# Optimization experiments

Measured on AMD Instinct MI355X. Metric: run time of the kernel, lower is better.

Reference implementation:

```python
import jax
import jax.numpy as jnp
from jax import lax
import numpy as np

D_MODEL = 1024
BATCH = 32
SEQ = 2048
DEPTH = 4

GRID_W = 64
N_MIXERS = 3
HEAD_DIM = 64
D_FF = 4 * D_MODEL
D_PLE = 256
NA_HEADS = D_MODEL // HEAD_DIM
NA_KH_MAX = 8
NA_KW = 16
GQA_HEADS = D_MODEL // HEAD_DIM
GQA_KV_HEADS = GQA_HEADS // 4
GQA_GROUP = GQA_HEADS // GQA_KV_HEADS
Q_BLOCK = 128
ROPE_THETA = 10000.0
ML_HEADS = 8
ML_DV = D_MODEL // ML_HEADS
ML_DQK = ML_DV // 2
ML_CHUNK = 64
N_A = (DEPTH + N_MIXERS - 1) // N_MIXERS
N_B = (DEPTH + N_MIXERS - 2) // N_MIXERS
N_C = DEPTH // N_MIXERS
DN_ALPHA = (2 * DEPTH) ** 0.25
DN_BETA = (8 * DEPTH) ** -0.25
EPS = 1e-6


def layer_norm(x, g, b):
    xf = x.astype(jnp.float32)
    mu = jnp.mean(xf, -1, keepdims=True)
    var = jnp.mean(jnp.square(xf - mu), -1, keepdims=True)
    return ((xf - mu) * lax.rsqrt(var + EPS) * g.astype(jnp.float32) + b.astype(jnp.float32)).astype(x.dtype)


def rms_norm(x, g):
    xf = x.astype(jnp.float32)
    return xf * lax.rsqrt(jnp.mean(jnp.square(xf), -1, keepdims=True) + EPS) * g.astype(jnp.float32)


def neighborhood_attention(x, w_qkv, rpb, w_o):
    bsz, seq, _ = x.shape
    rows = seq // GRID_W
    kh = min(NA_KH_MAX, rows)
    qkv = (x @ w_qkv).reshape(bsz, rows, GRID_W, 3, NA_HEADS, HEAD_DIM)
    q = qkv[:, :, :, 0] * HEAD_DIM ** -0.5
    k = qkv[:, :, :, 1]
    v = qkv[:, :, :, 2]
    col = np.arange(GRID_W)
    c0 = np.clip(col - NA_KW // 2, 0, GRID_W - NA_KW)
    col_in = (col[None, :] >= c0[:, None]) & (col[None, :] < c0[:, None] + NA_KW)
    dc = np.clip(col[None, :] - col[:, None], 1 - NA_KW, NA_KW - 1) + NA_KW - 1

    def row_block(r):
        r0 = jnp.clip(r - kh // 2, 0, rows - kh)
        q_r = lax.dynamic_index_in_dim(q, r, axis=1, keepdims=False)
        k_b = lax.dynamic_slice_in_dim(k, r0, kh, axis=1)
        v_b = lax.dynamic_slice_in_dim(v, r0, kh, axis=1)
        s = jnp.einsum('bqhd,bakhd->bhqak', q_r, k_b, preferred_element_type=jnp.float32)
        dr = r0 + jnp.arange(kh) - r + NA_KH_MAX - 1
        bias = rpb[:, dr[None, :, None], dc[:, None, :]].astype(jnp.float32)
        s = jnp.where(col_in[:, None, :], s + bias, -jnp.inf)
        pr = jax.nn.softmax(s, axis=(-2, -1))
        return jnp.einsum('bhqak,bakhd->bqhd', pr.astype(v.dtype), v_b)

    out = lax.map(row_block, jnp.arange(rows))
    return jnp.moveaxis(out, 0, 1).reshape(bsz, seq, D_MODEL) @ w_o


def axial_rope_tables(seq):
    t = jnp.arange(seq)
    row = (t // GRID_W).astype(jnp.float32)
    col = (t % GRID_W).astype(jnp.float32)
    n_pairs = HEAD_DIM // 4
    inv = ROPE_THETA ** (-jnp.arange(n_pairs, dtype=jnp.float32) / n_pairs)
    ang = jnp.concatenate([row[:, None] * inv, col[:, None] * inv], -1)
    return jnp.cos(ang), jnp.sin(ang)


def apply_rope(x, cos, sin):
    shape = (x.shape[1],) + (1,) * (x.ndim - 3) + (cos.shape[-1],)
    c = cos.reshape(shape)
    s = sin.reshape(shape)
    x0, x1 = x[..., 0::2], x[..., 1::2]
    return jnp.stack([x0 * c - x1 * s, x0 * s + x1 * c], -1).reshape(x.shape)


def gqa_axial(x, w_qkv, q_norm, k_norm, w_o):
    bsz, seq, _ = x.shape
    kvd = GQA_KV_HEADS * HEAD_DIM
    qkv = x @ w_qkv
    q = qkv[..., :D_MODEL].reshape(bsz, seq, GQA_KV_HEADS, GQA_GROUP, HEAD_DIM)
    k = qkv[..., D_MODEL:D_MODEL + kvd].reshape(bsz, seq, GQA_KV_HEADS, HEAD_DIM)
    v = qkv[..., D_MODEL + kvd:].reshape(bsz, seq, GQA_KV_HEADS, HEAD_DIM)
    cos, sin = axial_rope_tables(seq)
    q = (apply_rope(rms_norm(q, q_norm), cos, sin) * HEAD_DIM ** -0.5).astype(x.dtype)
    k = apply_rope(rms_norm(k, k_norm), cos, sin).astype(x.dtype)
    n_blk = seq // Q_BLOCK
    qb = jnp.moveaxis(q.reshape(bsz, n_blk, Q_BLOCK, GQA_KV_HEADS, GQA_GROUP, HEAD_DIM), 1, 0)

    def block(q_blk):
        s = jnp.einsum('bqkgd,bskd->bkgqs', q_blk, k, preferred_element_type=jnp.float32)
        pr = jax.nn.softmax(s, axis=-1)
        return jnp.einsum('bkgqs,bskd->bqkgd', pr.astype(v.dtype), v)

    out = lax.map(block, qb)
    return jnp.moveaxis(out, 0, 1).reshape(bsz, seq, D_MODEL) @ w_o


def mlstm_scan(q, k, v, log_i, log_f):
    bsz, nh, seq, dqk = q.shape
    dv = v.shape[-1]
    nc, L = seq // ML_CHUNK, ML_CHUNK
    qc, kc, vc = [jnp.moveaxis(a.reshape(bsz, nh, nc, L, a.shape[-1]), 2, 0) for a in (q, k, v)]
    ic, fc = [jnp.moveaxis(a.reshape(bsz, nh, nc, L), 2, 0) for a in (log_i, log_f)]
    tri = jnp.tril(jnp.ones((L, L), bool))

    def step(carry, xs):
        C, n, m = carry
        q_, k_, v_, li, lf = xs
        b = jnp.cumsum(lf, axis=-1)
        d = jnp.where(tri, b[..., :, None] - b[..., None, :] + li[..., None, :], -jnp.inf)
        inter = b + m[..., None]
        m_t = jnp.maximum(jnp.max(d, -1), inter)
        w = jnp.exp(d - m_t[..., None])
        s_inter = jnp.exp(inter - m_t)
        qk = jnp.einsum('bhtd,bhsd->bhts', q_, k_) * w
        num = s_inter[..., None] * jnp.einsum('bhtd,bhdv->bhtv', q_, C) + jnp.einsum('bhts,bhsv->bhtv', qk, v_)
        den = s_inter * jnp.einsum('bhtd,bhd->bht', q_, n) + jnp.sum(qk, -1)
        h = num / jnp.maximum(jnp.abs(den), jnp.exp(-m_t))[..., None]
        b_last = b[..., -1]
        g = b_last[..., None] - b + li
        m_new = jnp.maximum(b_last + m, jnp.max(g, -1))
        decay = jnp.exp(b_last + m - m_new)
        wk = jnp.exp(g - m_new[..., None])[..., None] * k_
        C_new = decay[..., None, None] * C + jnp.einsum('bhsd,bhsv->bhdv', wk, v_)
        n_new = decay[..., None] * n + jnp.sum(wk, -2)
        return (C_new, n_new, m_new), h

    init = (jnp.zeros((bsz, nh, dqk, dv), jnp.float32), jnp.zeros((bsz, nh, dqk), jnp.float32),
            jnp.zeros((bsz, nh), jnp.float32))
    _, h = lax.scan(step, init, (qc, kc, vc, ic, fc))
    return jnp.moveaxis(h, 0, 2).reshape(bsz, nh, seq, dv)


def mlstm_mixer(x, w_in, b_gates, norm_g, w_o):
    bsz, seq, _ = x.shape
    qk_w = ML_HEADS * ML_DQK
    z = x @ w_in

    def heads(a, dh):
        return a.reshape(bsz, seq, ML_HEADS, dh).transpose(0, 2, 1, 3).astype(jnp.float32)

    q = heads(z[..., :qk_w], ML_DQK) * ML_DQK ** -0.5
    k = heads(z[..., qk_w:2 * qk_w], ML_DQK)
    v = heads(z[..., 2 * qk_w:2 * qk_w + D_MODEL], ML_DV)
    o = jax.nn.sigmoid(z[..., 2 * qk_w + D_MODEL:2 * qk_w + 2 * D_MODEL].astype(jnp.float32))
    gates = (z[..., 2 * qk_w + 2 * D_MODEL:].astype(jnp.float32) + b_gates.astype(jnp.float32))
    gates = gates.reshape(bsz, seq, 4, ML_HEADS).transpose(2, 0, 3, 1)
    i_fw, f_fw, i_bw, f_bw = gates[0], gates[1], gates[2], gates[3]
    h_fw = mlstm_scan(q, k, v, i_fw, jax.nn.log_sigmoid(f_fw))
    flip = lambda a: jnp.flip(a, axis=2)
    h_bw = flip(mlstm_scan(flip(q), flip(k), flip(v), flip(i_bw), flip(jax.nn.log_sigmoid(f_bw))))
    h = (h_fw + h_bw).transpose(0, 2, 1, 3)
    h = rms_norm(h, norm_g.reshape(ML_HEADS, ML_DV)).reshape(bsz, seq, D_MODEL)
    return (o * h).astype(x.dtype) @ w_o


def setup_inputs(seed: int = 0) -> dict:
    key = jax.random.key(seed)
    ks = jax.random.split(key, 24)
    f32 = jnp.float32

    def dense(k, shape, scale=1.0):
        return jax.random.normal(k, shape, f32) * (shape[-2] ** -0.5) * scale

    def gain(k, shape):
        return 1.0 + 0.02 * jax.random.normal(k, shape, f32)

    def small(k, shape):
        return 0.02 * jax.random.normal(k, shape, f32)

    x = jax.random.normal(ks[0], (BATCH, SEQ, D_MODEL), f32)
    p = jax.random.normal(ks[1], (DEPTH, BATCH, SEQ, D_PLE), f32)
    na_scale = jnp.concatenate([jnp.ones((2 * D_MODEL,), f32), jnp.full((D_MODEL,), DN_BETA, f32)])
    na_w_qkv = dense(ks[2], (N_A, D_MODEL, 3 * D_MODEL)) * na_scale
    na_rpb = small(ks[3], (N_A, NA_HEADS, 2 * NA_KH_MAX - 1, 2 * NA_KW - 1))
    na_w_o = dense(ks[4], (N_A, D_MODEL, D_MODEL), DN_BETA)
    kvd = GQA_KV_HEADS * HEAD_DIM
    gq_scale = jnp.concatenate([jnp.ones((D_MODEL + kvd,), f32), jnp.full((kvd,), DN_BETA, f32)])
    gq_w_qkv = dense(ks[5], (N_B, D_MODEL, D_MODEL + 2 * kvd)) * gq_scale
    gq_q_norm = gain(ks[6], (N_B, HEAD_DIM))
    gq_k_norm = gain(ks[7], (N_B, HEAD_DIM))
    gq_w_o = dense(ks[8], (N_B, D_MODEL, D_MODEL), DN_BETA)
    ml_cols = 2 * ML_HEADS * ML_DQK + 2 * D_MODEL + 4 * ML_HEADS
    ml_w_in = dense(ks[9], (N_C, D_MODEL, ml_cols))
    f_bias = jnp.linspace(3.0, 6.0, ML_HEADS, dtype=f32)
    zero_b = jnp.zeros((ML_HEADS,), f32)
    ml_b_gates = (0.1 * jax.random.normal(ks[10], (N_C, 4, ML_HEADS), f32)
                  + jnp.stack([zero_b, f_bias, zero_b, f_bias])).reshape(N_C, 4 * ML_HEADS)
    ml_norm_g = gain(ks[11], (N_C, D_MODEL))
    ml_w_o = dense(ks[12], (N_C, D_MODEL, D_MODEL), DN_BETA)
    ln1_g = gain(ks[13], (DEPTH, D_MODEL))
    ln1_b = small(ks[14], (DEPTH, D_MODEL))
    w_ff1 = dense(ks[15], (DEPTH, D_MODEL, D_FF))
    w_ff2 = dense(ks[16], (DEPTH, D_FF, D_MODEL), DN_BETA)
    ln2_g = gain(ks[17], (DEPTH, D_MODEL))
    ln2_b = small(ks[18], (DEPTH, D_MODEL))
    w_ple_gate = dense(ks[19], (DEPTH, D_MODEL, D_MODEL))
    w_ple_proj = dense(ks[20], (DEPTH, D_PLE, D_MODEL), DN_BETA)
    return {'x': x, 'p': p, 'na_w_qkv': na_w_qkv, 'na_rpb': na_rpb, 'na_w_o': na_w_o,
            'gq_w_qkv': gq_w_qkv, 'gq_q_norm': gq_q_norm, 'gq_k_norm': gq_k_norm, 'gq_w_o': gq_w_o,
            'ml_w_in': ml_w_in, 'ml_b_gates': ml_b_gates, 'ml_norm_g': ml_norm_g, 'ml_w_o': ml_w_o,
            'ln1_g': ln1_g, 'ln1_b': ln1_b, 'w_ff1': w_ff1, 'w_ff2': w_ff2, 'ln2_g': ln2_g, 'ln2_b': ln2_b,
            'w_ple_gate': w_ple_gate, 'w_ple_proj': w_ple_proj}


def reference(x, p, na_w_qkv, na_rpb, na_w_o, gq_w_qkv, gq_q_norm, gq_k_norm, gq_w_o,
              ml_w_in, ml_b_gates, ml_norm_g, ml_w_o, ln1_g, ln1_b, w_ff1, w_ff2, ln2_g, ln2_b,
              w_ple_gate, w_ple_proj):
    for i in range(DEPTH):
        kind, j = i % N_MIXERS, i // N_MIXERS
        if kind == 0:
            mix = neighborhood_attention(x, na_w_qkv[j], na_rpb[j], na_w_o[j])
        elif kind == 1:
            mix = gqa_axial(x, gq_w_qkv[j], gq_q_norm[j], gq_k_norm[j], gq_w_o[j])
        else:
            mix = mlstm_mixer(x, ml_w_in[j], ml_b_gates[j], ml_norm_g[j], ml_w_o[j])
        x = layer_norm(DN_ALPHA * x + mix, ln1_g[i], ln1_b[i])
        hid = jnp.square(jax.nn.relu(x @ w_ff1[i]))
        ple = jax.nn.sigmoid(x @ w_ple_gate[i]) * (p[i] @ w_ple_proj[i])
        x = layer_norm(DN_ALPHA * x + hid @ w_ff2[i] + ple, ln2_g[i], ln2_b[i])
    return x
```

## Files before the change

kernel.hip:

```cpp
#include <hip/hip_runtime.h>
#include <hip/hip_cooperative_groups.h>
#include <cstdio>
#include <cstdint>
namespace cg = cooperative_groups;
namespace pg8 {
#define PG8_LAS __attribute__((address_space(3)))
typedef unsigned short bf16_t;
typedef short bf16x8 __attribute__((ext_vector_type(8)));
typedef float f32x4 __attribute__((ext_vector_type(4)));
typedef unsigned u32x4 __attribute__((ext_vector_type(4)));
constexpr int BM = 256, BK = 64, HALF = 128, HTB = HALF * BK * 2  , STAGE_BYTES = 8 * HTB, NXCD = 8, WGM = 8;

__host__ __device__ __forceinline__ int lds_byte(int r, int c) { const int st = (r >> 4) * 2 + (c >> 5), rr = r & 15, cc = c & 31, ob = rr * 64 + cc * 2; return st * 1024 + (ob ^ (((ob >> 9) & 1) << 5)); }
__host__ __device__ __forceinline__ void stage_rc(int b, int& R, int& C) { const int st = b / 1024, sb = b % 1024, swz = sb ^ (((sb >> 9) & 1) << 5); R = (st >> 1) * 16 + swz / 64; C = (st & 1) * 32 + (swz % 64) / 2; }
__host__ __device__ __forceinline__ int perm32(int rho) { const int n = rho >> 4, i = rho & 15; return 8 * (i >> 2) + 4 * n + (i & 3); }

struct Unit { int pm, pn; };
struct Gemm { const bf16_t* A; const bf16_t* Bt; int M, N, K; };

struct StaticOrder {
    int nM, nN, nwg, G, c;
    __host__ __device__ void init(int M, int N, int G_, int c_) { nM = M / BM; nN = N / BM; nwg = nM * nN; G = G_; c = c_; }
    __host__ __device__ bool next(int i, Unit& u) const {
        const long L = (long)i * G + c; if (L >= nwg) return false;
// ... 470 lines not shown
constexpr int M = 65536, D = 1024, SEQ = 2048, NBATCH = 32, FF = 4096, DPLE = 256, DEPTH = DEPTH_;
constexpr float DN_ALPHA = 1.6817928305074290f;
constexpr float LN_EPS = 1e-6f;
constexpr size_t MiB = 1u << 20;
constexpr size_t WS_W = 2 * MiB;
constexpr size_t WS_WIN = WS_W, WS_WO = WS_W + 28 * MiB, WS_W1G = WS_W + 36 * MiB, WS_W2 = WS_W + 76 * MiB, WS_WP = WS_W + 108 * MiB;
constexpr size_t WS_XN = 114 * MiB;
constexpr size_t WS_PB = 242 * MiB;
constexpr size_t WS_GATES = 274 * MiB;
constexpr size_t WS_QKV = 282 * MiB;
constexpr size_t WS_O = 698 * MiB;
constexpr size_t WS_PP = 826 * MiB;
constexpr size_t WS_H = 282 * MiB;
constexpr size_t WS_END = 954 * MiB;
constexpr int LDS_BYTES = 163840, LDS_CTL = LDS_BYTES - 512;

#define GAS __attribute__((address_space(1)))
#define LAS __attribute__((address_space(3)))
typedef unsigned short bf16;
typedef unsigned v4u __attribute__((ext_vector_type(4)));
typedef float f32x4 __attribute__((ext_vector_type(4)));
typedef short bf16x8 __attribute__((ext_vector_type(8)));
#define LDS_WAIT() asm volatile("s_waitcnt lgkmcnt(0)" ::: "memory")
__device__ __forceinline__ unsigned f2bf(float f) { unsigned u = __builtin_bit_cast(unsigned, f); return (u + 0x7fffu + ((u >> 16) & 1u)) >> 16; }
__device__ __forceinline__ unsigned pk2(float lo, float hi) { return f2bf(lo) | (f2bf(hi) << 16); }
__device__ __forceinline__ float bf2f(unsigned short h) { return __uint_as_float(((unsigned)h) << 16); }
__device__ __forceinline__ f32x4 mfma16(bf16x8 a, bf16x8 b, f32x4 c) { return __builtin_amdgcn_mfma_f32_16x16x32_bf16(a, b, c, 0, 0, 0); }
__device__ __forceinline__ float wave_sum(float v) {
#pragma unroll
    for (int o = 1; o < 64; o <<= 1) v += __shfl_xor(v, o);
    return v;
}

struct Args { const float* in[21]; float* out; unsigned char* ws; int skip, pad; };

__device__ __forceinline__ void p0_transpose_item(const float* W, int K, int N, bf16* WT, int row_off, LAS float* scr, int item, int lane) {
    const int nblk = N / 32, kb = item / nblk, nb = item % nblk, k0 = 64 * kb, n0 = 32 * nb;
#pragma unroll 8
    for (int i = 0; i < 32; ++i) { const int kk = 2 * i + (lane >> 5); scr[kk * 33 + (lane & 31)] = W[(size_t)(k0 + kk) * N + n0 + (lane & 31)]; }
    LDS_WAIT(); asm volatile("" ::: "memory");
    const int c = lane & 7;
#pragma unroll
    for (int j = 0; j < 4; ++j) { const int n = (lane >> 3) + 8 * j; const LAS float* s = scr + (8 * c) * 33 + n;
        v4u o; o.x = pk2(s[0 * 33], s[1 * 33]); o.y = pk2(s[2 * 33], s[3 * 33]); o.z = pk2(s[4 * 33], s[5 * 33]); o.w = pk2(s[6 * 33], s[7 * 33]);
        *(v4u*)(WT + (size_t)(row_off + n0 + n) * K + k0 + 8 * c) = o; }
    LDS_WAIT(); asm volatile("" ::: "memory");
}
struct WDesc { const float* src; int K, N; bf16* dst; int row_off; };
__device__ __forceinline__ WDesc wdesc(const Args& a, int idx) {
    const int l = idx / 6, kind = idx % 6; WDesc w; unsigned char* ws = a.ws;
    if (kind == 0) { w.K = 1024; w.row_off = 0; w.dst = (bf16*)(ws + WS_WIN + (size_t)l * 7 * MiB);
        if (l == 0) { w.src = a.in[2]; w.N = 3072; } else if (l == 1) { w.src = a.in[5]; w.N = 1536; } else if (l == 2) { w.src = a.in[9]; w.N = 3104; } else { w.src = a.in[2] + (size_t)1024 * 3072; w.N = 3072; } }
    else if (kind == 1) { w.K = 1024; w.N = 1024; w.row_off = 0; w.dst = (bf16*)(ws + WS_WO + (size_t)l * 2 * MiB);
        w.src = (l == 0) ? a.in[4] : (l == 1) ? a.in[8] : (l == 2) ? a.in[12] : a.in[4] + (size_t)1024 * 1024; }
    else if (kind == 2) { w.K = 1024; w.N = 4096; w.row_off = 0; w.dst = (bf16*)(ws + WS_W1G + (size_t)l * 10 * MiB); w.src = a.in[15] + (size_t)l * 1024 * 4096; }
    else if (kind == 3) { w.K = 1024; w.N = 1024; w.row_off = 4096; w.dst = (bf16*)(ws + WS_W1G + (size_t)l * 10 * MiB); w.src = a.in[19] + (size_t)l * 1024 * 1024; }
    else if (kind == 4) { w.K = 4096; w.N = 1024; w.row_off = 0; w.dst = (bf16*)(ws + WS_W2 + (size_t)l * 8 * MiB); w.src = a.in[16] + (size_t)l * 4096 * 1024; }
    else { w.K = 256; w.N = 1024; w.row_off = 0; w.dst = (bf16*)(ws + WS_WP + (size_t)l * (MiB / 2)); w.src = a.in[20] + (size_t)l * 256 * 1024; }
    return w;
}
__device__ __forceinline__ void cvt_rows(const float* src, bf16* dst, size_t n, int G) {
// ... 22 lines not shown
    for (int j = 0; j < 4; ++j) { const int c = (j >> 1) * 512 + 8 * lane + (j & 1) * 4; gv[j] = *(const f32x4*)(g + c); bv[j] = *(const f32x4*)(bta + c); }
    for (int m = gw; m < M; m += NGW) {
        bf16* xr = X + (size_t)m * D + 8 * lane;
        const v4u r0 = *(const v4u*)xr, r1 = *(const v4u*)(xr + 512);
        f32x4 v[4];
        v[0] = (f32x4){__uint_as_float(r0.x << 16), __uint_as_float(r0.x & 0xffff0000u), __uint_as_float(r0.y << 16), __uint_as_float(r0.y & 0xffff0000u)};
        v[1] = (f32x4){__uint_as_float(r0.z << 16), __uint_as_float(r0.z & 0xffff0000u), __uint_as_float(r0.w << 16), __uint_as_float(r0.w & 0xffff0000u)};
        v[2] = (f32x4){__uint_as_float(r1.x << 16), __uint_as_float(r1.x & 0xffff0000u), __uint_as_float(r1.y << 16), __uint_as_float(r1.y & 0xffff0000u)};
        v[3] = (f32x4){__uint_as_float(r1.z << 16), __uint_as_float(r1.z & 0xffff0000u), __uint_as_float(r1.w << 16), __uint_as_float(r1.w & 0xffff0000u)};
        float s = 0.f;
#pragma unroll
        for (int j = 0; j < 4; ++j) s += (v[j][0] + v[j][1]) + (v[j][2] + v[j][3]);
        const float mean = wave_sum(s) * (1.f / D); float s2 = 0.f;
#pragma unroll
        for (int j = 0; j < 4; ++j) { v[j] = v[j] - mean; s2 += (v[j][0] * v[j][0] + v[j][1] * v[j][1]) + (v[j][2] * v[j][2] + v[j][3] * v[j][3]); }
        const float rstd = 1.f / sqrtf(wave_sum(s2) * (1.f / D) + LN_EPS);
#pragma unroll
        for (int j = 0; j < 4; ++j) v[j] = v[j] * rstd * gv[j] + bv[j];
        if (outf) { float* o = outf + (size_t)m * D + 8 * lane; *(f32x4*)o = v[0]; *(f32x4*)(o + 4) = v[1]; *(f32x4*)(o + 512) = v[2]; *(f32x4*)(o + 516) = v[3]; }
        else { *(v4u*)xr = (v4u){pk2(v[0][0], v[0][1]), pk2(v[0][2], v[0][3]), pk2(v[1][0], v[1][1]), pk2(v[1][2], v[1][3])};
               *(v4u*)(xr + 512) = (v4u){pk2(v[2][0], v[2][1]), pk2(v[2][2], v[2][3]), pk2(v[3][0], v[3][1]), pk2(v[3][2], v[3][3])}; }
    }
}
typedef unsigned long long u64_t;
__device__ __forceinline__ void na_phase(const bf16* QKV, const float* rpb, bf16* O, LAS unsigned char* lds, int G) {
    const int tid = threadIdx.x, lane = tid & 63, wave = tid >> 6, l15 = lane & 15, quad = lane >> 4;
    const int jq = wave & 3, half = wave >> 2;
    LAS unsigned char* Kimg = lds;
    LAS unsigned char* Vimg = lds + 65536;
    LAS float* scr = (LAS float*)(lds + 131072);
    const int kc0 = (jq == 0) ? 0 : (jq == 1) ? 8 : (jq == 2) ? 24 : 32;
    const int c = jq * 16 + l15, c0 = min(max(c - 8, 0), 48);
    const int scol = tid >> 3, sch = tid & 7;
    for (int bh = blockIdx.x; bh < 512; bh += G) {
        const int b = bh >> 4, h = bh & 15; const size_t tokb = (size_t)b * 2048;
        const bf16* kbase = QKV + (tokb + scol) * 3072 + 1024 + h * 64 + sch * 8;
        const bf16* qbase = QKV + (tokb + c) * 3072 + h * 64 + quad * 8;
        const float* rp = rpb + h * (15 * 31);
        __syncthreads();
#define NA_STAGE_WRITE(kv, vv, slot) do { const int kidx_ = (slot) * 64 + scol; \
            *(LAS v4u*)(Kimg + kidx_ * 128 + ((sch ^ (kidx_ & 7)) * 16)) = (kv); \
            const unsigned vw_[4] = {(vv).x, (vv).y, (vv).z, (vv).w}; \
            _Pragma("unroll") for (int e_ = 0; e_ < 8; ++e_) { const int dh_ = sch * 8 + e_; \
                *(LAS bf16*)(Vimg + ((slot) * 64 + dh_) * 128 + (((scol >> 2) ^ (dh_ & 15)) * 8) + (scol & 3) * 2) = (bf16)((e_ & 1) ? (vw_[e_ >> 1] >> 16) : (vw_[e_ >> 1] & 0xffffu)); } } while (0)
#pragma unroll
        for (int g4 = 0; g4 < 2; ++g4) { v4u kk[4], vv[4];
// ... 1 lines not shown
            for (int i = 0; i < 4; ++i) { const bf16* p = kbase + (size_t)(g4 * 4 + i) * 64 * 3072; kk[i] = *(const v4u*)p; vv[i] = *(const v4u*)(p + 1024); }
#pragma unroll
            for (int i = 0; i < 4; ++i) NA_STAGE_WRITE(kk[i], vv[i], g4 * 4 + i); }
        bf16x8 qn0 = *(const bf16x8*)qbase, qn1 = *(const bf16x8*)(qbase + 32);
        __syncthreads();
        int prev_off = 1000; f32x4 bt[4][2];
#pragma unroll
        for (int ai = 0; ai < 4; ++ai) { bt[ai][0] = (f32x4){0.f, 0.f, 0.f, 0.f}; bt[ai][1] = (f32x4){0.f, 0.f, 0.f, 0.f}; }
        for (int r = 0; r < 32; ++r) {
            const int r0 = min(max(r - 4, 0), 24);
            const bf16x8 qf0 = qn0, qf1 = qn1;
            const bool slide = (r + 1 < 32) && (min(max(r - 3, 0), 24) != r0);
            v4u nk = {0u, 0u, 0u, 0u}, nv = {0u, 0u, 0u, 0u};
            if (slide) { const bf16* p = kbase + (size_t)(r0 + 8) * 64 * 3072; nk = *(const v4u*)p; nv = *(const v4u*)(p + 1024); }
            if (r + 1 < 32) { const bf16* p = qbase + (size_t)(r + 1) * 64 * 3072; qn0 = *(const bf16x8*)p; qn1 = *(const bf16x8*)(p + 32); }
            const int off = r0 - r;
            if (off != prev_off) { prev_off = off;
#pragma unroll
                for (int ai = 0; ai < 4; ++ai) { const int dr = off + half * 4 + ai + 7;
#pragma unroll
                    for (int cb = 0; cb < 2; ++cb)
#pragma unroll
                        for (int j = 0; j < 4; ++j) { const int kc = kc0 + cb * 16 + quad * 4 + j; const bool valid = (kc >= c0) && (kc < c0 + 16);
                            const int dc = min(max(kc - c + 15, 0), 30); const float bias = rp[dr * 31 + dc]; bt[ai][cb][j] = valid ? bias : -INFINITY; } } }
            f32x4 sc[4][2]; float mx = -INFINITY;
#pragma unroll
            for (int ai = 0; ai < 4; ++ai) { const int slot = (r0 + half * 4 + ai) & 7;
#pragma unroll
                for (int cb = 0; cb < 2; ++cb) { const int kidx = slot * 64 + kc0 + cb * 16 + l15; const LAS unsigned char* ka = Kimg + kidx * 128;
                    const bf16x8 k0 = *(const LAS bf16x8*)(ka + ((quad ^ (kidx & 7)) * 16)), k1 = *(const LAS bf16x8*)(ka + (((quad + 4) ^ (kidx & 7)) * 16));
                    f32x4 acc = {0.f, 0.f, 0.f, 0.f}; acc = mfma16(k0, qf0, acc); acc = mfma16(k1, qf1, acc);
                    acc = acc + bt[ai][cb];
                    mx = fmaxf(fmaxf(fmaxf(mx, acc[0]), fmaxf(acc[1], acc[2])), acc[3]); sc[ai][cb] = acc; } }
            mx = fmaxf(mx, __shfl_xor(mx, 16)); mx = fmaxf(mx, __shfl_xor(mx, 32));
            float sum = 0.f;
#pragma unroll
            for (int ai = 0; ai < 4; ++ai)
#pragma unroll
                for (int cb = 0; cb < 2; ++cb)
#pragma unroll
                    for (int j = 0; j < 4; ++j) { const float p = __expf(sc[ai][cb][j] - mx); sc[ai][cb][j] = p; sum += p; }
            sum += __shfl_xor(sum, 16); sum += __shfl_xor(sum, 32);
            f32x4 o[4];
#pragma unroll
            for (int db = 0; db < 4; ++db) o[db] = (f32x4){0.f, 0.f, 0.f, 0.f};
#pragma unroll
            for (int ai = 0; ai < 4; ++ai) { const int slot = (r0 + half * 4 + ai) & 7;
                const v4u pw = {pk2(sc[ai][0][0], sc[ai][0][1]), pk2(sc[ai][0][2], sc[ai][0][3]), pk2(sc[ai][1][0], sc[ai][1][1]), pk2(sc[ai][1][2], sc[ai][1][3])};
                const bf16x8 pb = __builtin_bit_cast(bf16x8, pw);
                const int ch = (kc0 >> 2) + quad;
#pragma unroll
                for (int db = 0; db < 4; ++db) { const LAS unsigned char* va = Vimg + (slot * 64 + db * 16 + l15) * 128;
                    const u64_t lo = *(const LAS u64_t*)(va + ((ch ^ l15) * 8)), hi = *(const LAS u64_t*)(va + (((ch + 4) ^ l15) * 8));
                    const v4u vw = {(unsigned)lo, (unsigned)(lo >> 32), (unsigned)hi, (unsigned)(hi >> 32)};
                    o[db] = mfma16(__builtin_bit_cast(bf16x8, vw), pb, o[db]); } }
            if (half == 1) { LAS float* s = scr + jq * 18 * 64 + lane; s[0] = mx; s[64] = sum;
#pragma unroll
                for (int db = 0; db < 4; ++db)
#pragma unroll
                    for (int j = 0; j < 4; ++j) s[(2 + db * 4 + j) * 64] = o[db][j]; }
            __syncthreads();
            if (half == 0) { const LAS float* s = scr + jq * 18 * 64 + lane; const float m1 = s[0], l1 = s[64];
                const float m = fmaxf(mx, m1), f0 = __expf(mx - m), f1 = __expf(m1 - m); const float inv = 1.0f / (sum * f0 + l1 * f1);
                const float g0 = f0 * inv, g1 = f1 * inv;
                bf16* op = O + (tokb + r * 64 + c) * 1024 + h * 64 + quad * 4;
#pragma unroll
                for (int db = 0; db < 4; ++db) { float v[4];
#pragma unroll
                    for (int j = 0; j < 4; ++j) v[j] = o[db][j] * g0 + s[(2 + db * 4 + j) * 64] * g1;
                    *(u64_t*)(op + db * 16) = (u64_t)pk2(v[0], v[1]) | ((u64_t)pk2(v[2], v[3]) << 32); } }
            if (slide) NA_STAGE_WRITE(nk, nv, r0 & 7);
            __syncthreads();
        }
#undef NA_STAGE_WRITE
    }
}
__device__ __forceinline__ void gq_normrope_phase(bf16* QKV, const float* qn, const float* kn, int G) {
    const size_t total = (size_t)M * 20 * 8, nth = (size_t)G * 512;
    for (size_t g = (size_t)blockIdx.x * 512 + threadIdx.x; g < total; g += nth) {
        const size_t item = g >> 3; const int l8 = (int)(g & 7); const size_t tok = item / 20; const int hv = (int)(item % 20);
        bf16* p = QKV + tok * 1536 + hv * 64 + l8 * 8;
        const v4u raw = *(const v4u*)p; const unsigned rw[4] = {raw.x, raw.y, raw.z, raw.w};
        float x[8]; float ss = 0.f;
#pragma unroll
        for (int e = 0; e < 4; ++e) { x[2 * e] = __uint_as_float(rw[e] << 16); x[2 * e + 1] = __uint_as_float(rw[e] & 0xffff0000u); ss += x[2 * e] * x[2 * e] + x[2 * e + 1] * x[2 * e + 1]; }
        ss += __shfl_xor(ss, 1); ss += __shfl_xor(ss, 2); ss += __shfl_xor(ss, 4);
// ... 17 lines not shown
    acc = mfma16(*(const LAS bf16x8*)ap, *(const LAS bf16x8*)bp, acc);
    acc = mfma16(*(const LAS bf16x8*)(ap + 32), *(const LAS bf16x8*)(bp + 32), acc);
    return acc;
}
__device__ __forceinline__ void ml_phase(const bf16* Z, const float* gates, const float* norm_g, bf16* HFW, bf16* O, LAS unsigned char* lds, int G) {
    const int tid = threadIdx.x, lane = tid & 63, wave = tid >> 6, l15 = lane & 15, quad = lane >> 4;
    LAS bf16* Qs = (LAS bf16*)(lds);
    LAS bf16* Ks = (LAS bf16*)(lds + 9216);
    LAS bf16* Vt = (LAS bf16*)(lds + 18432);
    LAS bf16* Kt = (LAS bf16*)(lds + 39168);
    LAS bf16* Ct = (LAS bf16*)(lds + 48384);
    LAS bf16* As = (LAS bf16*)(lds + 69120);
    LAS float* Hs = (LAS float*)(lds + 78336);
    LAS float* vec = (LAS float*)(lds + 112128);
    for (int unit = blockIdx.x; unit < 256; unit += G) {
        const int b = unit >> 3, h = unit & 7; const size_t tokb = (size_t)b * 2048;
        for (int dir = 0; dir < 2; ++dir) {
            for (int i = tid; i < 144 * 72; i += 512) Ct[i] = 0;
            for (int i = tid; i < 16 * 72; i += 512) Vt[128 * 72 + i] = (i < 72) ? (bf16)0x3F80 : (bf16)0;
            f32x4 cst[4], cst8 = {0.f, 0.f, 0.f, 0.f};
#pragma unroll
            for (int i = 0; i < 4; ++i) cst[i] = (f32x4){0.f, 0.f, 0.f, 0.f};
            float m_run = 0.f;
            __syncthreads();
            for (int cs = 0; cs < 32; ++cs) {
                const int t8 = tid >> 3, ch = tid & 7;
                const size_t tok8 = tokb + (size_t)(dir == 0 ? cs * 64 + t8 : 2047 - (cs * 64 + t8));
                {
                    const bf16* zr = Z + tok8 * 3072;
                    *(LAS v4u*)(Qs + t8 * 72 + ch * 8) = *(const v4u*)(zr + h * 64 + ch * 8);
                    *(LAS v4u*)(Ks + t8 * 72 + ch * 8) = *(const v4u*)(zr + 512 + h * 64 + ch * 8);
#pragma unroll
                    for (int i = 0; i < 2; ++i) { const int c16 = ch + 8 * i; const bf16x8 vv = *(const bf16x8*)(zr + 1024 + h * 128 + c16 * 8);
#pragma unroll
                        for (int e = 0; e < 8; ++e) Vt[(c16 * 8 + e) * 72 + t8] = (bf16)vv[e]; }
                }
                if (wave == 0) {
                    const size_t tok = tokb + (size_t)(dir == 0 ? cs * 64 + lane : 2047 - (cs * 64 + lane));
                    const float li = gates[tok * 32 + dir * 16 + h], f = gates[tok * 32 + dir * 16 + 8 + h];
                    const float lf = fminf(f, 0.f) - log1pf(__expf(-fabsf(f)));
                    float bs = lf;
#pragma unroll
                    for (int o = 1; o < 64; o <<= 1) { const float y = __shfl_up(bs, o); if (lane >= o) bs += y; }
                    const float u = li - bs; float pm = u;
#pragma unroll
                    for (int o = 1; o < 64; o <<= 1) { const float y = __shfl_up(pm, o); if (lane >= o) pm = fmaxf(pm, y); }
                    const float Mt = fmaxf(pm, m_run), sint = __expf(m_run - Mt), mt = bs + Mt;
                    vec[lane] = u; vec[64 + lane] = Mt; vec[128 + lane] = sint; vec[192 + lane] = __expf(-mt);
                    m_run = __shfl(mt, 63);
                }
                __syncthreads();
                {
                    const int tb = wave >> 1;
#pragma unroll
                    for (int i = 0; i < 2; ++i) { const int sb = 2 * (wave & 1) + i;
                        f32x4 acc = {0.f, 0.f, 0.f, 0.f}; if (sb <= tb) acc = tile_mma64(Qs, tb * 16, Ks, sb * 16, acc, l15, quad);
                        const int s = sb * 16 + l15; const float us = vec[s];
#pragma unroll
                        for (int j = 0; j < 4; ++j) { const int t = tb * 16 + 4 * quad + j; const float w = (s <= t) ? __expf(us - vec[64 + t]) : 0.f; As[t * 72 + s] = (bf16)f2bf(acc[j] * w); } }
                    const float w63 = __expf(vec[t8] - vec[64 + 63]);
                    const bf16x8 kk = *(const LAS bf16x8*)(Ks + t8 * 72 + ch * 8);
#pragma unroll
// ... 12 lines not shown
#pragma unroll
                            for (int j = 0; j < 4; ++j) { const int t = tb * 16 + 4 * quad + j; vec[256 + t] = vec[128 + t] * ag[j] + ah[j]; } } }
                }
                __syncthreads();
                {
                    const float decay = vec[128 + 63];
#pragma unroll
                    for (int db = 0; db < 4; ++db) { cst[db] = tile_mma64(Vt, wave * 16, Kt, db * 16, cst[db] * decay, l15, quad);
#pragma unroll
                        for (int j = 0; j < 4; ++j) Ct[(wave * 16 + 4 * quad + j) * 72 + db * 16 + l15] = (bf16)f2bf(cst[db][j]); }
                    if (wave < 4) { cst8 = tile_mma64(Vt, 128, Kt, wave * 16, cst8 * decay, l15, quad);
#pragma unroll
                        for (int j = 0; j < 4; ++j) Ct[(128 + 4 * quad + j) * 72 + wave * 16 + l15] = (bf16)f2bf(cst8[j]); }
                    const float dn = fmaxf(fabsf(vec[256 + t8]), vec[192 + t8]); const float rd = 1.0f / dn;
                    float hv[16];
#pragma unroll
                    for (int e = 0; e < 16; ++e) hv[e] = Hs[t8 * 132 + ch * 16 + e] * rd;
                    const size_t ho = tok8 * 1024 + h * 128 + ch * 16;
                    if (dir == 0) {
                        v4u w0, w1; w0.x = pk2(hv[0], hv[1]); w0.y = pk2(hv[2], hv[3]); w0.z = pk2(hv[4], hv[5]); w0.w = pk2(hv[6], hv[7]);
                        w1.x = pk2(hv[8], hv[9]); w1.y = pk2(hv[10], hv[11]); w1.z = pk2(hv[12], hv[13]); w1.w = pk2(hv[14], hv[15]);
                        *(v4u*)(HFW + ho) = w0; *(v4u*)(HFW + ho + 8) = w1;
                    } else {
                        const v4u f0 = *(const v4u*)(HFW + ho), f1 = *(const v4u*)(HFW + ho + 8);
                        const unsigned fw[8] = {f0.x, f0.y, f0.z, f0.w, f1.x, f1.y, f1.z, f1.w};
                        float ss = 0.f;
#pragma unroll
                        for (int e = 0; e < 8; ++e) { hv[2 * e] += __uint_as_float(fw[e] << 16); hv[2 * e + 1] += __uint_as_float(fw[e] & 0xffff0000u); ss += hv[2 * e] * hv[2 * e] + hv[2 * e + 1] * hv[2 * e + 1]; }
                        ss += __shfl_xor(ss, 1); ss += __shfl_xor(ss, 2); ss += __shfl_xor(ss, 4);
                        const float rinv = 1.0f / sqrtf(ss * (1.f / 128.f) + 1e-6f);
                        const bf16* og = Z + tok8 * 3072 + 2048 + h * 128 + ch * 16;
                        const v4u g0 = *(const v4u*)og, g1 = *(const v4u*)(og + 8);
                        const unsigned gw_[8] = {g0.x, g0.y, g0.z, g0.w, g1.x, g1.y, g1.z, g1.w};
                        const float* ng = norm_g + h * 128 + ch * 16;
                        unsigned ow[8];
#pragma unroll
                        for (int e = 0; e < 8; ++e) { const float o0 = 1.0f / (1.0f + __expf(-__uint_as_float(gw_[e] << 16))), o1 = 1.0f / (1.0f + __expf(-__uint_as_float(gw_[e] & 0xffff0000u)));
                            ow[e] = pk2(hv[2 * e] * rinv * ng[2 * e] * o0, hv[2 * e + 1] * rinv * ng[2 * e + 1] * o1); }
                        *(v4u*)(O + ho) = (v4u){ow[0], ow[1], ow[2], ow[3]}; *(v4u*)(O + ho + 8) = (v4u){ow[4], ow[5], ow[6], ow[7]};
                    }
                }
                __syncthreads();
            }
        }
    }
}
#define RLX_AGENT __ATOMIC_RELAXED, __HIP_MEMORY_SCOPE_AGENT
#define XB_TMO      128
#define XB_XCNT(j)  (256  + 64 * (j))
#define XB_XSUB(j)  (1280 + 64 * (j))
#define XB_XGEN(j)  (2304 + 64 * (j))
#define XB_TOP      3328
#define XB_TOPGEN   3392
#define XCD_BAR_WORDS 3456
#define XB_SPIN_CAP (1u << 18)

__device__ __forceinline__ unsigned xb_ld(unsigned* p)              { return __hip_atomic_load(p, __ATOMIC_RELAXED, __HIP_MEMORY_SCOPE_AGENT); }
__device__ __forceinline__ unsigned xb_add(unsigned* p, unsigned v) { return __hip_atomic_fetch_add(p, v, __ATOMIC_RELAXED, __HIP_MEMORY_SCOPE_AGENT); }
__device__ __forceinline__ unsigned xb_xcc_id() { return (unsigned)__builtin_amdgcn_s_getreg((3 << 11) | 20) & 0xFu; }
#define XB_SPIN(cond, bar) do { unsigned _sp = 0; while (cond) { __builtin_amdgcn_s_sleep(1); \
    if ((++_sp & 255u) == 0u) { if (xb_ld(&(bar)[XB_TMO])) break; if (_sp > XB_SPIN_CAP) { atomicAdd(&(bar)[XB_TMO], 1u); break; } } } } while (0)

struct XcdBarrier {
    unsigned* bar; unsigned x;
    volatile LAS unsigned* st;
};
// ... 37 lines not shown
            __builtin_amdgcn_fence(__ATOMIC_ACQUIRE, "agent");
            xb_add(&bar[XB_XGEN(b.x)], 1u);
            asm volatile("s_waitcnt vmcnt(0)" ::: "memory");
        } else {
            XB_SPIN(xb_ld(&bar[XB_XGEN(b.x)]) == gen, bar);
            __builtin_amdgcn_fence(__ATOMIC_ACQUIRE, "agent");
            asm volatile("s_waitcnt vmcnt(0)" ::: "memory");
        }
    }
    __syncthreads();
}

#define GSYNC() xcd_barrier(bar)
#define SKIP(bit) ((skipmask >> (bit)) & 1)
template <int L> __device__ __forceinline__ void layer_program(const Args& a, LAS unsigned char* lds, unsigned char* lds_raw, const int G, const XcdBarrier& bar, const int skipmask) {
    constexpr int kind = L % 3;
    unsigned char* ws = a.ws;
    bf16* XN = (bf16*)(ws + WS_XN); bf16* QKV = (bf16*)(ws + WS_QKV); bf16* OB = (bf16*)(ws + WS_O); bf16* PP = (bf16*)(ws + WS_PP); bf16* HB = (bf16*)(ws + WS_H);
    if (!SKIP(1)) { const bf16* Win = (const bf16*)(ws + WS_WIN + (size_t)L * 7 * MiB);
        if constexpr (kind == 2) { pg8::Gemm g{XN, Win, M, 3328, D}; pg8::StaticOrder S; S.init(M, 3328, G, (int)blockIdx.x);
            pg8::EpiMl E{QKV, (float*)(ws + WS_GATES), a.in[10]};
            pg8::gemm_phase<pg8::EpiMl, pg8::StaticOrder, true, true>(lds, g, S, E); }
        else { constexpr int N = (kind == 0) ? 3072 : 1536; pg8::Gemm g{XN, Win, M, N, D}; pg8::StaticOrder S; S.init(M, N, G, (int)blockIdx.x);
            pg8::EpiPlain E{QKV, N, (kind == 0) ? 1024 : 0, 0.125f};
            pg8::gemm_phase<pg8::EpiPlain, pg8::StaticOrder, true, true>(lds, g, S, E); } }
    if (!SKIP(2)) { pg8::Gemm g{(const bf16*)(ws + WS_PB), (const bf16*)(ws + WS_WP + (size_t)L * (MiB / 2)), M, D, DPLE}; pg8::StaticOrder S; S.init(M, D, G, (int)blockIdx.x);
        pg8::EpiPlain E{PP, D, 0, 1.f};
        pg8::gemm_phase<pg8::EpiPlain, pg8::StaticOrder, true, true>(lds, g, S, E); }
    GSYNC();
    if constexpr (kind == 1) { if (!SKIP(3)) gq_normrope_phase(QKV, a.in[6], a.in[7], G); GSYNC(); }
    if (!SKIP(4)) {
        if constexpr (kind == 0) na_phase(QKV, a.in[3] + (size_t)(L / 3) * 16 * 15 * 31, OB, lds, G);
        else if constexpr (kind == 1) { const attn_body::AttnTensors AT{(const attn_body::bf16*)QKV, (const attn_body::bf16*)(QKV + 1024), (const attn_body::bf16*)(QKV + 1280), (attn_body::bf16*)OB};
            const attn_body::StaticOrder S(G, (int)blockIdx.x); attn_body::attn_phase<attn_body::StaticOrder>((char*)lds_raw, AT, S); }
        else ml_phase(QKV, (const float*)(ws + WS_GATES), a.in[11], (bf16*)a.out, OB, lds, G);
    }
    GSYNC();
    if (!SKIP(5)) { pg8::Gemm g{OB, (const bf16*)(ws + WS_WO + (size_t)L * 2 * MiB), M, D, D}; pg8::StaticOrder S; S.init(M, D, G, (int)blockIdx.x);
        pg8::EpiResidBf E{XN, nullptr, DN_ALPHA};
        pg8::gemm_phase<pg8::EpiResidBf, pg8::StaticOrder, true, true>(lds, g, S, E); }
    GSYNC();
    if (!SKIP(6)) ln_phase_bf(XN, a.in[13] + (size_t)L * D, a.in[14] + (size_t)L * D, nullptr, G);
    GSYNC();
    if (!SKIP(7)) { pg8::Gemm g{XN, (const bf16*)(ws + WS_W1G + (size_t)L * 10 * MiB), M, FF + D, D}; pg8::StaticOrder S; S.init(M, FF + D, G, (int)blockIdx.x);
        pg8::EpiFf1 E{HB, PP};
        pg8::gemm_phase<pg8::EpiFf1, pg8::StaticOrder, true, true>(lds, g, S, E); }
    GSYNC();
    if (!SKIP(8)) { pg8::Gemm g{HB, (const bf16*)(ws + WS_W2 + (size_t)L * 8 * MiB), M, D, FF}; pg8::StaticOrder S; S.init(M, D, G, (int)blockIdx.x);
        pg8::EpiResidBf E{XN, PP, DN_ALPHA};
        pg8::gemm_phase<pg8::EpiResidBf, pg8::StaticOrder, true, true>(lds, g, S, E); }
    GSYNC();
    if (!SKIP(9)) { ln_phase_bf(XN, a.in[17] + (size_t)L * D, a.in[18] + (size_t)L * D, (L + 1 < DEPTH) ? nullptr : a.out, G);
        if constexpr (L + 1 < DEPTH) cvt_rows(a.in[1] + (size_t)(L + 1) * M * DPLE, (bf16*)(ws + WS_PB), (size_t)M * DPLE, G); }
    if constexpr (L + 1 < DEPTH) GSYNC();
}
__global__ void __launch_bounds__(NWAVES * 64, 2) fwd_megakernel(Args a) {
    extern __shared__ __attribute__((aligned(16))) unsigned char lds_raw[];
    LAS unsigned char* lds = (LAS unsigned char*)lds_raw;
    cg::grid_group grid = cg::this_grid();
    const int G = gridDim.x;
    { volatile LAS unsigned* z = (volatile LAS unsigned*)(lds + LDS_CTL); if (threadIdx.x < 64) z[threadIdx.x] = 0u; }
    __syncthreads();
    const XcdBarrier bar = xcd_barrier_post((unsigned*)a.ws + 4096, (volatile LAS unsigned*)(lds + LDS_CTL + 64));
#ifdef PROBE_SKIP
#ifndef PROBE_LAYERS
#define PROBE_LAYERS 15
#endif
    {
        const int skipmask = a.skip;
        if (!SKIP(0)) prologue_phase(a, lds, G);
        GSYNC();
        if ((PROBE_LAYERS >> 0) & 1) layer_program<0>(a, lds, lds_raw, G, bar, skipmask); GSYNC();
        if ((PROBE_LAYERS >> 1) & 1) layer_program<1>(a, lds, lds_raw, G, bar, skipmask); GSYNC();
        if ((PROBE_LAYERS >> 2) & 1) layer_program<2>(a, lds, lds_raw, G, bar, skipmask); GSYNC();
        if ((PROBE_LAYERS >> 3) & 1) layer_program<3>(a, lds, lds_raw, G, bar, skipmask); GSYNC();
    }
// ... 41 lines not shown
```

Baseline: 9.662 ms.

## Fuse first LayerNorm into out-proj GEMM panels, prefetch mLSTM chunks, use exp2

The out-projection GEMM now walks whole 256-row panels per workgroup, and once the last column tile of a panel is written it applies the first LayerNorm to those rows. This removes a separate LN phase and one grid-wide barrier per layer. The next-layer PLE input conversion moves into the FF1 phase. The mLSTM chunk loop software-prefetches the next chunk's Q/K/V, gates and backward-pass operands into registers. Separately, neighbourhood attention folds log2(e) into the Q scale and RPB so it can use exp2, and bf16 packing switches to a hardware convert builtin. The panel-per-workgroup order gives coarser load balance, and an unused atomic-counter LnOrder is also added.

```diff
diff --git a/kernel.hip b/kernel.hip
--- a/kernel.hip
+++ b/kernel.hip
@@ -516,8 +516,9 @@
 typedef float f32x4 __attribute__((ext_vector_type(4)));
 typedef short bf16x8 __attribute__((ext_vector_type(8)));
 #define LDS_WAIT() asm volatile("s_waitcnt lgkmcnt(0)" ::: "memory")
-__device__ __forceinline__ unsigned f2bf(float f) { unsigned u = __builtin_bit_cast(unsigned, f); return (u + 0x7fffu + ((u >> 16) & 1u)) >> 16; }
-__device__ __forceinline__ unsigned pk2(float lo, float hi) { return f2bf(lo) | (f2bf(hi) << 16); }
+typedef float f32x2_t_ __attribute__((ext_vector_type(2))); typedef __bf16 bf16x2_t_ __attribute__((ext_vector_type(2)));
+__device__ __forceinline__ unsigned pk2(float lo, float hi) { const f32x2_t_ v = {lo, hi}; const bf16x2_t_ b = __builtin_convertvector(v, bf16x2_t_); return __builtin_bit_cast(unsigned, b); }
+__device__ __forceinline__ unsigned f2bf(float f) { return pk2(f, f) & 0xffffu; }
 __device__ __forceinline__ float bf2f(unsigned short h) { return __uint_as_float(((unsigned)h) << 16); }
 __device__ __forceinline__ f32x4 mfma16(bf16x8 a, bf16x8 b, f32x4 c) { return __builtin_amdgcn_mfma_f32_16x16x32_bf16(a, b, c, 0, 0, 0); }
 __device__ __forceinline__ float wave_sum(float v) {
@@ -530,7 +531,7 @@
 
 __device__ __forceinline__ void p0_transpose_item(const float* W, int K, int N, bf16* WT, int row_off, LAS float* scr, int item, int lane) {
     const int nblk = N / 32, kb = item / nblk, nb = item % nblk, k0 = 64 * kb, n0 = 32 * nb;
-#pragma unroll 8
+#pragma unroll
     for (int i = 0; i < 32; ++i) { const int kk = 2 * i + (lane >> 5); scr[kk * 33 + (lane & 31)] = W[(size_t)(k0 + kk) * N + n0 + (lane & 31)]; }
     LDS_WAIT(); asm volatile("" ::: "memory");
     const int c = lane & 7;
@@ -599,6 +600,72 @@
                *(v4u*)(xr + 512) = (v4u){pk2(v[2][0], v[2][1]), pk2(v[2][2], v[2][3]), pk2(v[3][0], v[3][1]), pk2(v[3][2], v[3][3])}; }
     }
 }
+
+__device__ __forceinline__ void ln_rows32(bf16* X, int row0, const float* g, const float* bta, float* outf) {
+    const int lane = threadIdx.x & 63;
+    f32x4 gv[4], bv[4];
+#pragma unroll
+    for (int j = 0; j < 4; ++j) { const int c = (j >> 1) * 512 + 8 * lane + (j & 1) * 4; gv[j] = *(const f32x4*)(g + c); bv[j] = *(const f32x4*)(bta + c); }
+    for (int it = 0; it < 8; ++it) {
+        v4u r0[4], r1[4];
+#pragma unroll
+        for (int q = 0; q < 4; ++q) { const bf16* xr = X + (size_t)(row0 + it * 4 + q) * D + 8 * lane; r0[q] = *(const v4u*)xr; r1[q] = *(const v4u*)(xr + 512); }
+#pragma unroll
+        for (int q = 0; q < 4; ++q) {
+            f32x4 v[4];
+            v[0] = (f32x4){__uint_as_float(r0[q].x << 16), __uint_as_float(r0[q].x & 0xffff0000u), __uint_as_float(r0[q].y << 16), __uint_as_float(r0[q].y & 0xffff0000u)};
+            v[1] = (f32x4){__uint_as_float(r0[q].z << 16), __uint_as_float(r0[q].z & 0xffff0000u), __uint_as_float(r0[q].w << 16), __uint_as_float(r0[q].w & 0xffff0000u)};
+            v[2] = (f32x4){__uint_as_float(r1[q].x << 16), __uint_as_float(r1[q].x & 0xffff0000u), __uint_as_float(r1[q].y << 16), __uint_as_float(r1[q].y & 0xffff0000u)};
+            v[3] = (f32x4){__uint_as_float(r1[q].z << 16), __uint_as_float(r1[q].z & 0xffff0000u), __uint_as_float(r1[q].w << 16), __uint_as_float(r1[q].w & 0xffff0000u)};
+            float s = 0.f;
+#pragma unroll
+            for (int j = 0; j < 4; ++j) s += (v[j][0] + v[j][1]) + (v[j][2] + v[j][3]);
+            const float mean = wave_sum(s) * (1.f / D); float s2 = 0.f;
+#pragma unroll
+            for (int j = 0; j < 4; ++j) { v[j] = v[j] - mean; s2 += (v[j][0] * v[j][0] + v[j][1] * v[j][1]) + (v[j][2] * v[j][2] + v[j][3] * v[j][3]); }
+            const float rstd = 1.f / sqrtf(wave_sum(s2) * (1.f / D) + LN_EPS);
+#pragma unroll
+            for (int j = 0; j < 4; ++j) v[j] = v[j] * rstd * gv[j] + bv[j];
+            const size_t ro = (size_t)(row0 + it * 4 + q) * D + 8 * lane;
+            if (outf) { float* o = outf + ro; *(f32x4*)o = v[0]; *(f32x4*)(o + 4) = v[1]; *(f32x4*)(o + 512) = v[2]; *(f32x4*)(o + 516) = v[3]; }
+            else { bf16* xr = X + ro; *(v4u*)xr = (v4u){pk2(v[0][0], v[0][1]), pk2(v[0][2], v[0][3]), pk2(v[1][0], v[1][1]), pk2(v[1][2], v[1][3])};
+                   *(v4u*)(xr + 512) = (v4u){pk2(v[2][0], v[2][1]), pk2(v[2][2], v[2][3]), pk2(v[3][0], v[3][1]), pk2(v[3][2], v[3][3])}; }
+        }
+    }
+}
+struct LnOrder {
+    pg8::StaticOrder base; bf16* X; const float* g; const float* bta; float* outf; unsigned* cnt; volatile LAS unsigned* flag;
+    __device__ __forceinline__ bool next(int i, pg8::Unit& u) const { return base.next(i, u); }
+    __device__ __forceinline__ void a_ready(const pg8::Unit&) const {}
+    __device__ __forceinline__ void done(const pg8::Unit& u) const {
+        asm volatile("s_waitcnt vmcnt(0)" ::: "memory");
+        __builtin_amdgcn_s_barrier();
+        if (threadIdx.x == 0) {
+            __builtin_amdgcn_fence(__ATOMIC_RELEASE, "agent");
+            const unsigned old = __hip_atomic_fetch_add(cnt + u.pm, 1u, __ATOMIC_RELAXED, __HIP_MEMORY_SCOPE_AGENT);
+            if (old == 3u) __builtin_amdgcn_fence(__ATOMIC_ACQUIRE, "agent");
+            flag[0] = old;
+        }
+        asm volatile("s_waitcnt vmcnt(0) lgkmcnt(0)" ::: "memory");
+        __builtin_amdgcn_s_barrier();
+        asm volatile("" ::: "memory");
+        if (flag[0] == 3u) ln_rows32(X, u.pm * 256 + (int)(threadIdx.x >> 6) * 32, g, bta, outf);
+    }
+};
+
+struct PanelLnOrder {
+    int nM, G, c; bf16* X; const float* g; const float* bta; float* outf;
+    __device__ __forceinline__ bool next(int i, pg8::Unit& u) const { const int p = (i >> 2) * G + c; if (p >= nM) return false; u.pm = p; u.pn = i & 3; return true; }
+    __device__ __forceinline__ void a_ready(const pg8::Unit&) const {}
+    __device__ __forceinline__ void done(const pg8::Unit& u) const {
+        if (u.pn == 3) {
+            asm volatile("s_waitcnt vmcnt(0)" ::: "memory");
+            __builtin_amdgcn_s_barrier();
+            asm volatile("" ::: "memory");
+            ln_rows32(X, u.pm * 256 + (int)(threadIdx.x >> 6) * 32, g, bta, outf);
+        }
+    }
+};
 typedef unsigned long long u64_t;
 __device__ __forceinline__ void na_phase(const bf16* QKV, const float* rpb, bf16* O, LAS unsigned char* lds, int G) {
     const int tid = threadIdx.x, lane = tid & 63, wave = tid >> 6, l15 = lane & 15, quad = lane >> 4;
@@ -646,7 +713,7 @@
                     for (int cb = 0; cb < 2; ++cb)
 #pragma unroll
                         for (int j = 0; j < 4; ++j) { const int kc = kc0 + cb * 16 + quad * 4 + j; const bool valid = (kc >= c0) && (kc < c0 + 16);
-                            const int dc = min(max(kc - c + 15, 0), 30); const float bias = rp[dr * 31 + dc]; bt[ai][cb][j] = valid ? bias : -INFINITY; } } }
+                            const int dc = min(max(kc - c + 15, 0), 30); const float bias = rp[dr * 31 + dc] * 1.4426950408889634f; bt[ai][cb][j] = valid ? bias : -INFINITY; } } }
             f32x4 sc[4][2]; float mx = -INFINITY;
 #pragma unroll
             for (int ai = 0; ai < 4; ++ai) { const int slot = (r0 + half * 4 + ai) & 7;
@@ -663,7 +730,7 @@
 #pragma unroll
                 for (int cb = 0; cb < 2; ++cb)
 #pragma unroll
-                    for (int j = 0; j < 4; ++j) { const float p = __expf(sc[ai][cb][j] - mx); sc[ai][cb][j] = p; sum += p; }
+                    for (int j = 0; j < 4; ++j) { const float p = __builtin_amdgcn_exp2f(sc[ai][cb][j] - mx); sc[ai][cb][j] = p; sum += p; }
             sum += __shfl_xor(sum, 16); sum += __shfl_xor(sum, 32);
             f32x4 o[4];
 #pragma unroll
@@ -685,7 +752,7 @@
                     for (int j = 0; j < 4; ++j) s[(2 + db * 4 + j) * 64] = o[db][j]; }
             __syncthreads();
             if (half == 0) { const LAS float* s = scr + jq * 18 * 64 + lane; const float m1 = s[0], l1 = s[64];
-                const float m = fmaxf(mx, m1), f0 = __expf(mx - m), f1 = __expf(m1 - m); const float inv = 1.0f / (sum * f0 + l1 * f1);
+                const float m = fmaxf(mx, m1), f0 = __builtin_amdgcn_exp2f(mx - m), f1 = __builtin_amdgcn_exp2f(m1 - m); const float inv = 1.0f / (sum * f0 + l1 * f1);
                 const float g0 = f0 * inv, g1 = f1 * inv;
                 bf16* op = O + (tokb + r * 64 + c) * 1024 + h * 64 + quad * 4;
 #pragma unroll
@@ -749,22 +816,30 @@
 #pragma unroll
             for (int i = 0; i < 4; ++i) cst[i] = (f32x4){0.f, 0.f, 0.f, 0.f};
             float m_run = 0.f;
+            const int t8 = tid >> 3, ch = tid & 7;
+#define ML_TOK(cs_, t_) (tokb + (size_t)(dir == 0 ? (cs_) * 64 + (t_) : 2047 - ((cs_) * 64 + (t_))))
+            v4u pq, pk; bf16x8 pv[2]; float pli = 0.f, pf = 0.f;
+#define ML_FETCH(cs_) do { const bf16* zr_ = Z + ML_TOK(cs_, t8) * 3072; pq = *(const v4u*)(zr_ + h * 64 + ch * 8); pk = *(const v4u*)(zr_ + 512 + h * 64 + ch * 8); \
+                pv[0] = *(const bf16x8*)(zr_ + 1024 + h * 128 + ch * 8); pv[1] = *(const bf16x8*)(zr_ + 1024 + h * 128 + (ch + 8) * 8); \
+                if (wave == 0) { const size_t tk_ = ML_TOK(cs_, lane); pli = gates[tk_ * 32 + dir * 16 + h]; pf = gates[tk_ * 32 + dir * 16 + 8 + h]; } } while (0)
+            ML_FETCH(0);
             __syncthreads();
             for (int cs = 0; cs < 32; ++cs) {
-                const int t8 = tid >> 3, ch = tid & 7;
-                const size_t tok8 = tokb + (size_t)(dir == 0 ? cs * 64 + t8 : 2047 - (cs * 64 + t8));
+                const size_t tok8 = ML_TOK(cs, t8);
                 {
-                    const bf16* zr = Z + tok8 * 3072;
-                    *(LAS v4u*)(Qs + t8 * 72 + ch * 8) = *(const v4u*)(zr + h * 64 + ch * 8);
-                    *(LAS v4u*)(Ks + t8 * 72 + ch * 8) = *(const v4u*)(zr + 512 + h * 64 + ch * 8);
-#pragma unroll
-                    for (int i = 0; i < 2; ++i) { const int c16 = ch + 8 * i; const bf16x8 vv = *(const bf16x8*)(zr + 1024 + h * 128 + c16 * 8);
-#pragma unroll
-                        for (int e = 0; e < 8; ++e) Vt[(c16 * 8 + e) * 72 + t8] = (bf16)vv[e]; }
+                    *(LAS v4u*)(Qs + t8 * 72 + ch * 8) = pq;
+                    *(LAS v4u*)(Ks + t8 * 72 + ch * 8) = pk;
+#pragma unroll
+                    for (int i = 0; i < 2; ++i) { const int c16 = ch + 8 * i;
+#pragma unroll
+                        for (int e = 0; e < 8; ++e) Vt[(c16 * 8 + e) * 72 + t8] = (bf16)pv[i][e]; }
                 }
+                const float li = pli, f = pf;
+                if (cs + 1 < 32) ML_FETCH(cs + 1);
+                v4u hf0 = {0u, 0u, 0u, 0u}, hf1 = {0u, 0u, 0u, 0u}, og0 = {0u, 0u, 0u, 0u}, og1 = {0u, 0u, 0u, 0u};
+                if (dir == 1) { const bf16* hp = HFW + tok8 * 1024 + h * 128 + ch * 16; hf0 = *(const v4u*)hp; hf1 = *(const v4u*)(hp + 8);
+                    const bf16* og = Z + tok8 * 3072 + 2048 + h * 128 + ch * 16; og0 = *(const v4u*)og; og1 = *(const v4u*)(og + 8); }
                 if (wave == 0) {
-                    const size_t tok = tokb + (size_t)(dir == 0 ? cs * 64 + lane : 2047 - (cs * 64 + lane));
-                    const float li = gates[tok * 32 + dir * 16 + h], f = gates[tok * 32 + dir * 16 + 8 + h];
                     const float lf = fminf(f, 0.f) - log1pf(__expf(-fabsf(f)));
                     float bs = lf;
 #pragma unroll
@@ -823,16 +898,13 @@
                         w1.x = pk2(hv[8], hv[9]); w1.y = pk2(hv[10], hv[11]); w1.z = pk2(hv[12], hv[13]); w1.w = pk2(hv[14], hv[15]);
                         *(v4u*)(HFW + ho) = w0; *(v4u*)(HFW + ho + 8) = w1;
                     } else {
-                        const v4u f0 = *(const v4u*)(HFW + ho), f1 = *(const v4u*)(HFW + ho + 8);
-                        const unsigned fw[8] = {f0.x, f0.y, f0.z, f0.w, f1.x, f1.y, f1.z, f1.w};
+                        const unsigned fw[8] = {hf0.x, hf0.y, hf0.z, hf0.w, hf1.x, hf1.y, hf1.z, hf1.w};
                         float ss = 0.f;
 #pragma unroll
                         for (int e = 0; e < 8; ++e) { hv[2 * e] += __uint_as_float(fw[e] << 16); hv[2 * e + 1] += __uint_as_float(fw[e] & 0xffff0000u); ss += hv[2 * e] * hv[2 * e] + hv[2 * e + 1] * hv[2 * e + 1]; }
                         ss += __shfl_xor(ss, 1); ss += __shfl_xor(ss, 2); ss += __shfl_xor(ss, 4);
                         const float rinv = 1.0f / sqrtf(ss * (1.f / 128.f) + 1e-6f);
-                        const bf16* og = Z + tok8 * 3072 + 2048 + h * 128 + ch * 16;
-                        const v4u g0 = *(const v4u*)og, g1 = *(const v4u*)(og + 8);
-                        const unsigned gw_[8] = {g0.x, g0.y, g0.z, g0.w, g1.x, g1.y, g1.z, g1.w};
+                        const unsigned gw_[8] = {og0.x, og0.y, og0.z, og0.w, og1.x, og1.y, og1.z, og1.w};
                         const float* ng = norm_g + h * 128 + ch * 16;
                         unsigned ow[8];
 #pragma unroll
@@ -843,6 +915,8 @@
                 }
                 __syncthreads();
             }
+#undef ML_FETCH
+#undef ML_TOK
         }
     }
 }
@@ -926,7 +1000,7 @@
             pg8::EpiMl E{QKV, (float*)(ws + WS_GATES), a.in[10]};
             pg8::gemm_phase<pg8::EpiMl, pg8::StaticOrder, true, true>(lds, g, S, E); }
         else { constexpr int N = (kind == 0) ? 3072 : 1536; pg8::Gemm g{XN, Win, M, N, D}; pg8::StaticOrder S; S.init(M, N, G, (int)blockIdx.x);
-            pg8::EpiPlain E{QKV, N, (kind == 0) ? 1024 : 0, 0.125f};
+            pg8::EpiPlain E{QKV, N, (kind == 0) ? 1024 : 0, 0.125f * 1.4426950408889634f};
             pg8::gemm_phase<pg8::EpiPlain, pg8::StaticOrder, true, true>(lds, g, S, E); } }
     if (!SKIP(2)) { pg8::Gemm g{(const bf16*)(ws + WS_PB), (const bf16*)(ws + WS_WP + (size_t)L * (MiB / 2)), M, D, DPLE}; pg8::StaticOrder S; S.init(M, D, G, (int)blockIdx.x);
         pg8::EpiPlain E{PP, D, 0, 1.f};
@@ -940,13 +1014,13 @@
         else ml_phase(QKV, (const float*)(ws + WS_GATES), a.in[11], (bf16*)a.out, OB, lds, G);
     }
     GSYNC();
-    if (!SKIP(5)) { pg8::Gemm g{OB, (const bf16*)(ws + WS_WO + (size_t)L * 2 * MiB), M, D, D}; pg8::StaticOrder S; S.init(M, D, G, (int)blockIdx.x);
+    if (!SKIP(5)) { pg8::Gemm g{OB, (const bf16*)(ws + WS_WO + (size_t)L * 2 * MiB), M, D, D};
+        PanelLnOrder S; S.nM = M / 256; S.G = G; S.c = (int)blockIdx.x; S.X = XN; S.g = a.in[13] + (size_t)L * D; S.bta = a.in[14] + (size_t)L * D; S.outf = nullptr;
         pg8::EpiResidBf E{XN, nullptr, DN_ALPHA};
-        pg8::gemm_phase<pg8::EpiResidBf, pg8::StaticOrder, true, true>(lds, g, S, E); }
+        pg8::gemm_phase<pg8::EpiResidBf, PanelLnOrder, true, true>(lds, g, S, E); }
     GSYNC();
-    if (!SKIP(6)) ln_phase_bf(XN, a.in[13] + (size_t)L * D, a.in[14] + (size_t)L * D, nullptr, G);
-    GSYNC();
-    if (!SKIP(7)) { pg8::Gemm g{XN, (const bf16*)(ws + WS_W1G + (size_t)L * 10 * MiB), M, FF + D, D}; pg8::StaticOrder S; S.init(M, FF + D, G, (int)blockIdx.x);
+    if (!SKIP(7)) { if constexpr (L + 1 < DEPTH) cvt_rows(a.in[1] + (size_t)(L + 1) * M * DPLE, (bf16*)(ws + WS_PB), (size_t)M * DPLE, G);
+        pg8::Gemm g{XN, (const bf16*)(ws + WS_W1G + (size_t)L * 10 * MiB), M, FF + D, D}; pg8::StaticOrder S; S.init(M, FF + D, G, (int)blockIdx.x);
         pg8::EpiFf1 E{HB, PP};
         pg8::gemm_phase<pg8::EpiFf1, pg8::StaticOrder, true, true>(lds, g, S, E); }
     GSYNC();
@@ -954,8 +1028,7 @@
         pg8::EpiResidBf E{XN, PP, DN_ALPHA};
         pg8::gemm_phase<pg8::EpiResidBf, pg8::StaticOrder, true, true>(lds, g, S, E); }
     GSYNC();
-    if (!SKIP(9)) { ln_phase_bf(XN, a.in[17] + (size_t)L * D, a.in[18] + (size_t)L * D, (L + 1 < DEPTH) ? nullptr : a.out, G);
-        if constexpr (L + 1 < DEPTH) cvt_rows(a.in[1] + (size_t)(L + 1) * M * DPLE, (bf16*)(ws + WS_PB), (size_t)M * DPLE, G); }
+    if (!SKIP(9)) ln_phase_bf(XN, a.in[17] + (size_t)L * D, a.in[18] + (size_t)L * D, (L + 1 < DEPTH) ? nullptr : a.out, G);
     if constexpr (L + 1 < DEPTH) GSYNC();
 }
 __global__ void __launch_bounds__(NWAVES * 64, 2) fwd_megakernel(Args a) {
```

Result: faster. 9.472 ms (-2.0%).
